# Performance work log

Hardware: AMD Instinct MI355X
Metric: run time of the kernel (lower is better)

The kernel has to match this reference:

```python
"""Hybrid HGRN2 / chunked spatial-gating-MLP decoder trunk: one inference step for two request groups.

Layer i uses token mixer (i mod 2): even layers run an HGRN2 gated linear recurrence with
state expansion, odd layers run a causal chunked gMLP spatial-gating unit over 128-position
chunks. Every layer's token mixer is followed by a dense SwiGLU FFN. Both sub-layers use
DeepNorm post-normalisation: x <- LayerNorm(ALPHA * x + sublayer(x)).

Inputs:
  x_prompt   (BATCH, SEQ, D_MODEL)          new sequences, positions 0..SEQ-1
  x_sample   (DEC_BATCH, DEC_SEQ, D_MODEL)  new tokens at positions PAST_LEN..PAST_LEN+DEC_SEQ-1
  state_hgrn (N_A_LAYERS, DEC_BATCH, H_A, DK_A, DV_A)  recurrent matrix state of each HGRN2 layer
  weights: see setup_inputs()

Returns (y_prompt, y_sample, hgrn_state_prompt, hgrn_state_sample, chunk_v_prompt, chunk_v_sample):
  y_prompt          (BATCH, SEQ, D_MODEL)
  y_sample          (DEC_BATCH, DEC_SEQ, D_MODEL)
  hgrn_state_prompt (N_A_LAYERS, BATCH, H_A, DK_A, DV_A)      state after position SEQ-1
  hgrn_state_sample (N_A_LAYERS, DEC_BATCH, H_A, DK_A, DV_A)  state after position PAST_LEN+DEC_SEQ-1
  chunk_v_prompt    (N_B_LAYERS, BATCH, min(SEQ, CHUNK_B), D_INNER_B)  normalised v rows of the last prompt chunk
  chunk_v_sample    (N_B_LAYERS, DEC_BATCH, DEC_SEQ, D_INNER_B)        normalised v rows of the newly opened chunk
"""
import math
import jax, jax.numpy as jnp
from jax import lax

D_MODEL = 1024
BATCH = 8
SEQ = 2048
DEPTH = 4
DEC_BATCH = 128
DEC_SEQ = 1

N_MIXERS = 2
N_A_LAYERS = (DEPTH + 1) // 2
N_B_LAYERS = DEPTH // 2
DK_A = 128
H_A = D_MODEL // DK_A
DV_A = D_MODEL // H_A
CHUNK_A = 32
CHUNK_B = 128
D_INNER_B = D_MODEL
G_B = 8
DG_B = D_INNER_B // G_B
D_FF = -(-(8 * D_MODEL) // (3 * 256)) * 256
ALPHA = (2 * DEPTH) ** 0.25
BETA = (8 * DEPTH) ** -0.25
LN_EPS = 1e-5
RMS_EPS = 1e-6


def layer_norm(x, g, b):
    xf = x.astype(jnp.float32)
    mu = jnp.mean(xf, axis=-1, keepdims=True)
    var = jnp.mean(jnp.square(xf - mu), axis=-1, keepdims=True)
    return ((xf - mu) * lax.rsqrt(var + LN_EPS) * g + b).astype(x.dtype)


def rms_norm(x, g):
    xf = x.astype(jnp.float32)
    return xf * lax.rsqrt(jnp.mean(jnp.square(xf), axis=-1, keepdims=True) + RMS_EPS) * g


def hgrn2_recurrence(q, k, v, logf, s0):
    """S_t = diag(f_t) S_{t-1} + k_t v_t^T, o_t = S_t^T q_t, evaluated chunkwise (exact per token).
    q, k, logf: (B, L, H, DK) float32; v: (B, L, H, DV); s0: (B, H, DK, DV)."""
    b, L, h, dk = q.shape
    dv = v.shape[-1]
    c = math.gcd(L, CHUNK_A)
    n = L // c

    def to_chunks(a):
        return a.reshape(b, n, c, h, a.shape[-1]).transpose(1, 0, 3, 2, 4)

    causal = jnp.tril(jnp.ones((c, c), dtype=bool))[:, :, None]

    def step(s, blk):
        qb, kb, vb, gb = blk
        g = jnp.cumsum(gb, axis=2)
        o_inter = jnp.einsum("bhtk,bhkv->bhtv", qb * jnp.exp(g), s)
        diff = g[:, :, :, None, :] - g[:, :, None, :, :]
        decay = jnp.exp(jnp.where(causal, diff, -jnp.inf))
        a = jnp.einsum("bhtk,bhsk,bhtsk->bhts", qb, kb, decay)
        o_intra = jnp.einsum("bhts,bhsv->bhtv", a, vb)
        g_end = g[:, :, -1:, :]
        s_new = jnp.exp(g_end[:, :, 0, :, None]) * s + jnp.einsum(
            "bhsk,bhsv->bhkv", kb * jnp.exp(g_end - g), vb)
        return s_new, o_inter + o_intra

    s_fin, o = lax.scan(step, s0, (to_chunks(q), to_chunks(k), to_chunks(v), to_chunks(logf)))
    o = o.transpose(1, 0, 3, 2, 4).reshape(b, L, h, dv)
    return o, s_fin


def hgrn2_mixer(x, lower_bound, w_in, norm_g, w_out, s0):
    """HGRN2 token mixer. x: (B, L, D); lower_bound: (H_A*DK_A,); s0: (B, H_A, DK_A, DV_A)."""
    b, L, _ = x.shape
    dq = H_A * DK_A
    proj = (x @ w_in).astype(jnp.float32)
    q_raw, f_raw, i_raw, g_raw = jnp.split(proj, [dq, 2 * dq, 2 * dq + H_A * DV_A], axis=-1)
    q = jax.nn.silu(q_raw).reshape(b, L, H_A, DK_A) * (DK_A ** -0.5)
    f = lower_bound + (1.0 - lower_bound) * jax.nn.sigmoid(f_raw)
    k = (1.0 - f).reshape(b, L, H_A, DK_A)
    logf = jnp.log(f).reshape(b, L, H_A, DK_A)
    v = i_raw.reshape(b, L, H_A, DV_A)
    o, s_fin = hgrn2_recurrence(q, k, v, logf, s0.astype(jnp.float32))
    o = rms_norm(o, norm_g) * jax.nn.silu(g_raw).reshape(b, L, H_A, DV_A)
    y = o.reshape(b, L, H_A * DV_A).astype(x.dtype) @ w_out
    return y, s_fin


def chunk_mlp(x, w_in, ln_g, ln_b, w_s, b_s, w_out):
    """Causal chunked spatial gating: u * (tril(W_s) v + b) per 128-position chunk and channel group.
    x: (B, L, D) with L a multiple of CHUNK_B or L <= CHUNK_B (chunk starts at a 128-aligned position)."""
    b, L, _ = x.shape
    hdn = jax.nn.gelu(x @ w_in, approximate=False)
    u, v = jnp.split(hdn, 2, axis=-1)
    v = layer_norm(v, ln_g, ln_b)
    c = min(L, CHUNK_B)
    n = L // c
    w = jnp.tril(w_s[:, :c, :c])
    bias = b_s[:, :c].T[None, None, :, :, None]
    mixed = jnp.einsum("gts,bnsgd->bntgd", w, v.reshape(b, n, c, G_B, DG_B)) + bias
    y = (u * mixed.reshape(b, L, D_INNER_B)).astype(x.dtype) @ w_out
    return y, v[:, L - c:]


def swiglu_ffn(x, w_in, w_out):
    gate, up = jnp.split(x @ w_in, 2, axis=-1)
    return (jax.nn.silu(gate) * up) @ w_out


def setup_inputs(seed: int = 0) -> dict:
    key = jax.random.key(seed)
    ks = jax.random.split(key, 19)
    f32 = jnp.float32

    def nrm(k, shape, scale):
        return jax.random.normal(k, shape, f32) * scale

    return {
        "x_prompt": nrm(ks[0], (BATCH, SEQ, D_MODEL), 1.0),
        "x_sample": nrm(ks[1], (DEC_BATCH, DEC_SEQ, D_MODEL), 1.0),
        "state_hgrn": nrm(ks[2], (N_A_LAYERS, DEC_BATCH, H_A, DK_A, DV_A), 0.5),
        "ln_mix_g": 1.0 + nrm(ks[3], (DEPTH, D_MODEL), 0.05),
        "ln_mix_b": nrm(ks[4], (DEPTH, D_MODEL), 0.05),
        "ln_ffn_g": 1.0 + nrm(ks[5], (DEPTH, D_MODEL), 0.05),
        "ln_ffn_b": nrm(ks[6], (DEPTH, D_MODEL), 0.05),
        "a_lb_raw": nrm(ks[7], (DEPTH, H_A * DK_A), 0.5),
        "a_w_in": nrm(ks[8], (N_A_LAYERS, D_MODEL, 2 * H_A * DK_A + 2 * H_A * DV_A), D_MODEL ** -0.5),
        "a_norm_g": 1.0 + nrm(ks[9], (N_A_LAYERS, DV_A), 0.05),
        "a_w_out": nrm(ks[10], (N_A_LAYERS, H_A * DV_A, D_MODEL), BETA * (H_A * DV_A) ** -0.5),
        "b_w_in": nrm(ks[11], (N_B_LAYERS, D_MODEL, 2 * D_INNER_B), D_MODEL ** -0.5),
        "b_ln_g": 1.0 + nrm(ks[12], (N_B_LAYERS, D_INNER_B), 0.05),
        "b_ln_b": nrm(ks[13], (N_B_LAYERS, D_INNER_B), 0.05),
        "b_w_s": nrm(ks[14], (N_B_LAYERS, G_B, CHUNK_B, CHUNK_B), CHUNK_B ** -0.5),
        "b_bias_s": 1.0 + nrm(ks[15], (N_B_LAYERS, G_B, CHUNK_B), 0.1),
        "b_w_out": nrm(ks[16], (N_B_LAYERS, D_INNER_B, D_MODEL), BETA * D_INNER_B ** -0.5),
        "ffn_w_in": nrm(ks[17], (DEPTH, D_MODEL, 2 * D_FF), D_MODEL ** -0.5),
        "ffn_w_out": nrm(ks[18], (DEPTH, D_FF, D_MODEL), BETA * D_FF ** -0.5),
    }


def reference(x_prompt, x_sample, state_hgrn, ln_mix_g, ln_mix_b, ln_ffn_g, ln_ffn_b,
              a_lb_raw, a_w_in, a_norm_g, a_w_out, b_w_in, b_ln_g, b_ln_b, b_w_s, b_bias_s,
              b_w_out, ffn_w_in, ffn_w_out):
    p = jax.nn.softmax(a_lb_raw.astype(jnp.float32), axis=0)
    lower_bounds = jnp.cumsum(p, axis=0) - p[0]

    def trunk(x, hgrn_init):
        hgrn_out, v_out = [], []
        for layer in range(DEPTH):
            j = layer // N_MIXERS
            if layer % N_MIXERS == 0:
                h, s = hgrn2_mixer(x, lower_bounds[layer], a_w_in[j], a_norm_g[j], a_w_out[j], hgrn_init[j])
                hgrn_out.append(s.astype(state_hgrn.dtype))
            else:
                h, v_rows = chunk_mlp(x, b_w_in[j], b_ln_g[j], b_ln_b[j], b_w_s[j], b_bias_s[j], b_w_out[j])
                v_out.append(v_rows)
            x = layer_norm(ALPHA * x + h, ln_mix_g[layer], ln_mix_b[layer])
            x = layer_norm(ALPHA * x + swiglu_ffn(x, ffn_w_in[layer], ffn_w_out[layer]),
                           ln_ffn_g[layer], ln_ffn_b[layer])
        return x, jnp.stack(hgrn_out), jnp.stack(v_out)

    prompt_init = jnp.zeros((N_A_LAYERS, x_prompt.shape[0], H_A, DK_A, DV_A), jnp.float32)
    y_prompt, hgrn_state_prompt, chunk_v_prompt = trunk(x_prompt, prompt_init)
    y_sample, hgrn_state_sample, chunk_v_sample = trunk(x_sample, state_hgrn)
    return (y_prompt, y_sample, hgrn_state_prompt, hgrn_state_sample, chunk_v_prompt, chunk_v_sample)
```

## Files before the change

kernel.hip:

```cpp
#include <hip/hip_runtime.h>
#include <hip/hip_cooperative_groups.h>
#include <cstdio>
namespace cg = cooperative_groups;

typedef unsigned short bf16_t;
typedef short bf16x8 __attribute__((ext_vector_type(8)));
typedef float f32x4 __attribute__((ext_vector_type(4)));
typedef float f32x2 __attribute__((ext_vector_type(2)));

constexpr int P = 16384, SR = 128, MT = P + SR, D = 1024, DFF = 2816;
constexpr float ALPHA = 1.681792830507429f;
constexpr float LN_EPS = 1e-5f, RMS_EPS = 1e-6f;
constexpr int LDS_BYTES = 131072 + 64 + 2048;

constexpr size_t al256(size_t x) { return (x + 255) & ~(size_t)255; }
constexpr size_t SZ_ACT = (size_t)MT * D * 2;
constexpr size_t OFF_WT_A_IN = 0;
constexpr size_t OFF_WT_A_OUT = OFF_WT_A_IN + (size_t)2 * 4096 * 1024 * 2;
constexpr size_t OFF_WT_B_IN = OFF_WT_A_OUT + (size_t)2 * 1024 * 1024 * 2;
constexpr size_t OFF_WT_B_OUT = OFF_WT_B_IN + (size_t)2 * 2048 * 1024 * 2;
constexpr size_t OFF_WT_F_IN = OFF_WT_B_OUT + (size_t)2 * 1024 * 1024 * 2;
constexpr size_t OFF_WT_F_OUT = OFF_WT_F_IN + (size_t)4 * 5632 * 1024 * 2;
constexpr size_t OFF_C1_A = OFF_WT_F_OUT + (size_t)4 * 1024 * 2816 * 2;
constexpr size_t OFF_C2_A = OFF_C1_A + 2 * 4096 * 4;
// ... 349 lines not shown
                const int c4 = jj * 4; f32x4 ga = (f32x4){0.f, 0.f, 0.f, 0.f}, ua = ga;
#pragma unroll
                for (int w = 0; w < 8; ++w) { ga += *(const f32x4*)(red + ((w * 2 + 0) * 32 + rr) * 32 + c4); ua += *(const f32x4*)(red + ((w * 2 + 1) * 32 + rr) * 32 + c4); }
                epi_quad2(e, row, lcol + c4, ga, ua, mu, rstd, pva, pvb, pvx, pvy);
            }
        } else {
            const int t = jj >> 3, c4 = (jj & 7) * 4; f32x4 v = (f32x4){0.f, 0.f, 0.f, 0.f};
#pragma unroll
            for (int w = 0; w < 8; ++w) v += *(const f32x4*)(red + ((w * 2 + t) * 32 + rr) * 32 + c4);
            const f32x4 r = epi_quad<KIND>(e, row, ecol, v, mu, rstd, pva, pvb, pvx);
            if constexpr (KIND == 1 || KIND == 3) {
                float s = (r[0] + r[1]) + (r[2] + r[3]), q = (r[0] * r[0] + r[1] * r[1]) + (r[2] * r[2] + r[3] * r[3]);
                s += __shfl_xor(s, 1); s += __shfl_xor(s, 2); s += __shfl_xor(s, 4); s += __shfl_xor(s, 8);
                q += __shfl_xor(q, 1); q += __shfl_xor(q, 2); q += __shfl_xor(q, 4); q += __shfl_xor(q, 8);
                if (jj == 0 && (KIND == 1 || cu >= 16)) e.opart[(size_t)row * 16 + (cu & 15)] = make_float2(s, q);
            }
        }
        __syncthreads();
    }
}

template <int KIND> __device__ __forceinline__ void run_gemm(unsigned char* shm, const pg8::Gemm& g, const Epi& e) {
    pg8::StaticOrder S; S.init(g.M, g.N, (int)gridDim.x, (int)blockIdx.x);
    BigEpi<KIND> E{e};
    if (e.stat) {
        const int c = (int)blockIdx.x, pm = 8 * (c & 7) + ((c >> 3) & 7);
        if (threadIdx.x < 256) { float mu, rstd; rowstat_full(e.stat, pm * 256 + (int)threadIdx.x, mu, rstd); ((float2*)(shm + TAB_OFF))[threadIdx.x] = make_float2(mu, rstd); }
        __syncthreads();
    }
    pg8::gemm_phase((PG8_LAS unsigned char*)shm, g, S, E);
    __syncthreads();
    small_gemm<KIND>(shm, g.A, g.Bt, g.N, g.K, e);
}

struct MatDesc { const float* src; bf16_t* dst; int K, N; const float* gain; const float* bias; float* c1; float* c2; int swiglu; };
__device__ __forceinline__ int mat_tiles(int id) { return id < 2 ? 64 : id < 4 ? 16 : id < 6 ? 32 : id < 8 ? 16 : id < 12 ? 88 : 16; }
__device__ __forceinline__ void get_mat(const Params& p, int id, MatDesc& m) {
    unsigned char* ws = p.ws; m.gain = nullptr; m.bias = nullptr; m.c1 = nullptr; m.c2 = nullptr; m.swiglu = 0;
    if (id < 2) { const int j = id; m.src = p.in[8] + (size_t)j * 1024 * 4096; m.dst = (bf16_t*)(ws + OFF_WT_A_IN) + (size_t)j * 4096 * 1024; m.K = 1024; m.N = 4096;
        if (j > 0) { m.gain = p.in[5] + (2 * j - 1) * 1024; m.bias = p.in[6] + (2 * j - 1) * 1024; }
        m.c1 = (float*)(ws + OFF_C1_A) + j * 4096; m.c2 = (float*)(ws + OFF_C2_A) + j * 4096; }
    else if (id < 4) { const int j = id - 2; m.src = p.in[10] + (size_t)j * 1024 * 1024; m.dst = (bf16_t*)(ws + OFF_WT_A_OUT) + (size_t)j * 1024 * 1024; m.K = 1024; m.N = 1024; }
    else if (id < 6) { const int j = id - 4; m.src = p.in[11] + (size_t)j * 1024 * 2048; m.dst = (bf16_t*)(ws + OFF_WT_B_IN) + (size_t)j * 2048 * 1024; m.K = 1024; m.N = 2048;
        m.gain = p.in[5] + (2 * j) * 1024; m.bias = p.in[6] + (2 * j) * 1024;
        m.c1 = (float*)(ws + OFF_C1_B) + j * 2048; m.c2 = (float*)(ws + OFF_C2_B) + j * 2048; }
    else if (id < 8) { const int j = id - 6; m.src = p.in[16] + (size_t)j * 1024 * 1024; m.dst = (bf16_t*)(ws + OFF_WT_B_OUT) + (size_t)j * 1024 * 1024; m.K = 1024; m.N = 1024; }
    else if (id < 12) { const int l = id - 8; m.src = p.in[17] + (size_t)l * 1024 * 5632; m.dst = (bf16_t*)(ws + OFF_WT_F_IN) + (size_t)l * 5632 * 1024; m.K = 1024; m.N = 5632;
        m.gain = p.in[3] + l * 1024; m.bias = p.in[4] + l * 1024;
        m.c1 = (float*)(ws + OFF_C1_F) + l * 5632; m.c2 = (float*)(ws + OFF_C2_F) + l * 5632; m.swiglu = 1; }
    else { const int l = id - 12; m.src = p.in[18] + (size_t)l * 2816 * 1024; m.dst = (bf16_t*)(ws + OFF_WT_F_OUT) + (size_t)l * 1024 * 2816; m.K = 2816; m.N = 1024; }
}
__device__ __forceinline__ void phase_prep(const Params& p, unsigned char* shm) {
    int tid_ = threadIdx.x; asm volatile("" : "+v"(tid_)); const int tid = tid_;
    unsigned short* tile = (unsigned short*)shm;
    float* red = (float*)(shm + 64 * 264 * 2);
    for (int task = blockIdx.x; task < 672; task += gridDim.x) {
        int id = 0, t = task; while (t >= mat_tiles(id)) { t -= mat_tiles(id); ++id; }
        MatDesc m; get_mat(p, id, m);
        const int n0 = t * 64;
        int nd0 = n0;
        if (m.swiglu) { const int c = n0 < 2816 ? n0 : n0 - 2816; nd0 = (c >> 7) * 256 + (c & 127) + (n0 < 2816 ? 0 : 128); }
        const int kk = tid >> 4, n4 = (tid & 15) * 4;
        float c1a[4] = {0.f, 0.f, 0.f, 0.f}, c2a[4] = {0.f, 0.f, 0.f, 0.f};
        float4 wq[8]; float gq[8], bq[8];
#pragma unroll
        for (int p8 = 0; p8 < 8; ++p8) { const int k = p8 * 32 + kk; wq[p8] = *(const float4*)(m.src + (size_t)k * m.N + n0 + n4); gq[p8] = m.gain ? m.gain[k] : 1.0f; bq[p8] = m.bias ? m.bias[k] : 0.0f; }
        for (int k0 = 0; k0 < m.K; k0 += 256) {
#pragma unroll
            for (int p8 = 0; p8 < 8; ++p8) {
                const float wv[4] = {wq[p8].x, wq[p8].y, wq[p8].z, wq[p8].w};
#pragma unroll
                for (int i = 0; i < 4; ++i) { const unsigned short r = f2bf(wv[i] * gq[p8]); tile[(n4 + i) * 264 + p8 * 32 + kk] = r; c1a[i] += bf2f(r); c2a[i] += bq[p8] * wv[i]; }
            }
            if (k0 + 256 < m.K) {
#pragma unroll
                for (int p8 = 0; p8 < 8; ++p8) { const int k = k0 + 256 + p8 * 32 + kk; wq[p8] = *(const float4*)(m.src + (size_t)k * m.N + n0 + n4); gq[p8] = m.gain ? m.gain[k] : 1.0f; bq[p8] = m.bias ? m.bias[k] : 0.0f; }
            }
            asm volatile("s_waitcnt lgkmcnt(0)" ::: "memory"); __builtin_amdgcn_s_barrier(); asm volatile("" ::: "memory");
            const int n = tid >> 3, cl = n & 31, nrow = (n & 32) + 16 * ((cl >> 2) & 1) + 4 * (cl >> 3) + (cl & 3);
#pragma unroll
            for (int p2 = 0; p2 < 4; ++p2) { const int k8 = (tid & 7) * 8 + p2 * 64; const uint4 v = *(const uint4*)&tile[n * 264 + k8]; *(uint4*)(m.dst + (size_t)(nd0 + nrow) * m.K + k0 + k8) = v; }
            asm volatile("s_waitcnt lgkmcnt(0)" ::: "memory"); __builtin_amdgcn_s_barrier(); asm volatile("" ::: "memory");
        }
        if (m.c1) {
#pragma unroll
            for (int i = 0; i < 4; ++i) { red[(0 * 32 + kk) * 64 + n4 + i] = c1a[i]; red[(1 * 32 + kk) * 64 + n4 + i] = c2a[i]; }
            __syncthreads();
            if (tid < 128) { const int which = tid >> 6, n = tid & 63; float s = 0.f; for (int k2 = 0; k2 < 32; ++k2) s += red[(which * 32 + k2) * 64 + n]; (which ? m.c2 : m.c1)[nd0 + n] = s; }
            __syncthreads();
        }
    }
    bf16_t* X0 = (bf16_t*)(p.ws + OFF_X0);
    for (size_t i = (size_t)blockIdx.x * 512 + tid; i < (size_t)MT * 256; i += (size_t)gridDim.x * 512) {
        const size_t e0 = i * 4; const float* src = e0 < (size_t)P * D ? p.in[0] + e0 : p.in[1] + (e0 - (size_t)P * D);
        st_bf4(X0 + e0, *(const f32x4*)src);
    }
    if (blockIdx.x == 0) {
        float* LB = (float*)(p.ws + OFF_LB);
        for (int c = tid; c < 1024; c += 512) {
            const float r0 = p.in[7][c], r1 = p.in[7][1024 + c], r2 = p.in[7][2048 + c], r3 = p.in[7][3072 + c];
            const float mx = fmaxf(fmaxf(r0, r1), fmaxf(r2, r3));
            const float e0 = expf(r0 - mx), e1 = expf(r1 - mx), e2 = expf(r2 - mx), e3 = expf(r3 - mx);
            LB[c] = 0.f; LB[1024 + c] = (e1 + e2) / (e0 + e1 + e2 + e3);
            float* ONES = (float*)(p.ws + OFF_ONES); ONES[c] = 1.0f; ONES[1024 + c] = 0.0f;
        }
    }
}

__device__ __forceinline__ void unpack8(const uint4 r, float* d) {
    *(float4*)d = make_float4(bf2f(r.x & 0xffffu), bf2f(r.x >> 16), bf2f(r.y & 0xffffu), bf2f(r.y >> 16));
    *(float4*)(d + 4) = make_float4(bf2f(r.z & 0xffffu), bf2f(r.z >> 16), bf2f(r.w & 0xffffu), bf2f(r.w >> 16));
}
__device__ __forceinline__ void phase_hgrn_pre(const Params& p, unsigned char* shm) {
    bf16_t* RAWq = (bf16_t*)shm;
    bf16_t* RAWk = RAWq + 64 * 128;
    bf16_t* Qm = RAWk + 64 * 128;
    bf16_t* Km = Qm + 64 * 136;
    bf16_t* KmT = Km + 64 * 136;
    bf16_t* AmL = KmT + 128 * 72;
    float* tot = (float*)(AmL + 64 * 72);
    bf16_t* Q = (bf16_t*)(p.ws + OFF_Q); const bf16_t* Kb = (const bf16_t*)(p.ws + OFF_K); bf16_t* KT = (bf16_t*)(p.ws + OFF_ZMIX); float* EV = (float*)(p.ws + OFF_STM);
    bf16_t* AM = (bf16_t*)(p.ws + OFF_AM);
    int tid_ = threadIdx.x; asm volatile("" : "+v"(tid_));
    const int tid = tid_, tq = tid >> 7, kcol = tid & 127, lt = tid >> 3, lseg = (tid & 7) * 16, wid = tid >> 6, lane = tid & 63, fr = lane & 15, fq = lane >> 4;
#define PRE_BAR() do { asm volatile("s_waitcnt lgkmcnt(0)" ::: "memory"); __builtin_amdgcn_s_barrier(); asm volatile("" ::: "memory"); } while (0)
    uint4 nq0, nq1, nk0, nk1;
    { const int it0 = (int)blockIdx.x, c0 = it0 & 31, h0 = (it0 >> 5) & 7, b0 = it0 >> 8; const size_t g0 = (size_t)(b0 * 2048 + c0 * 64 + lt) * 1024 + h0 * 128 + lseg;
      nq0 = *(const uint4*)(Q + g0); nq1 = *(const uint4*)(Q + g0 + 8); nk0 = *(const uint4*)(Kb + g0); nk1 = *(const uint4*)(Kb + g0 + 8); }
    for (int item = blockIdx.x; item < 2048; item += gridDim.x) {
        const int c = item & 31, h = (item >> 5) & 7, b = item >> 8;
        const size_t goff = (size_t)(b * 2048 + c * 64 + lt) * 1024 + h * 128 + lseg;
        *(uint4*)(RAWq + lt * 128 + lseg) = nq0; *(uint4*)(RAWq + lt * 128 + lseg + 8) = nq1;
        *(uint4*)(RAWk + lt * 128 + lseg) = nk0; *(uint4*)(RAWk + lt * 128 + lseg + 8) = nk1;
        { const int itn = item + (int)gridDim.x;
          if (itn < 2048) { const int cn = itn & 31, hn = (itn >> 5) & 7, bn = itn >> 8; const size_t gn = (size_t)(bn * 2048 + cn * 64 + lt) * 1024 + hn * 128 + lseg;
            nq0 = *(const uint4*)(Q + gn); nq1 = *(const uint4*)(Q + gn + 8); nk0 = *(const uint4*)(Kb + gn); nk1 = *(const uint4*)(Kb + gn + 8); } }
        PRE_BAR();
        float lf[16], kv[16]; float cs = 0.f;
#pragma unroll
        for (int i = 0; i < 16; ++i) { kv[i] = bf2f(RAWk[(16 * tq + i) * 128 + kcol]); lf[i] = __builtin_amdgcn_logf(fmaxf(1.0f - kv[i], 1e-6f)); cs += lf[i]; }
        tot[tq * 128 + kcol] = cs;
        PRE_BAR();
        {
            const float t0 = tot[kcol], t1 = tot[128 + kcol], t2 = tot[256 + kcol], t3 = tot[384 + kcol];
            float g = (tq > 0 ? t0 : 0.f) + (tq > 1 ? t1 : 0.f) + (tq > 2 ? t2 : 0.f);
            const float gmid = t0 + t1;
            if (tq == 0) { float* ev = EV + (size_t)(b * 32 + c) * 1024 + h * 128 + kcol; ev[0] = __builtin_amdgcn_exp2f(gmid); ev[262144] = __builtin_amdgcn_exp2f(t2 + t3); }
            unsigned kmt[8];
#pragma unroll
            for (int i = 0; i < 16; i += 2) {
                const int t = 16 * tq + i;
                const float ga = g + lf[i], gb = ga + lf[i + 1]; g = gb;
                const float qa = bf2f(RAWq[t * 128 + kcol]), qb = bf2f(RAWq[(t + 1) * 128 + kcol]);
                const unsigned pq = cvt_pk_bf16(qa * __builtin_amdgcn_exp2f(fminf(ga - gmid, 126.f)), qb * __builtin_amdgcn_exp2f(fminf(gb - gmid, 126.f)));
                const unsigned pk = cvt_pk_bf16(kv[i] * __builtin_amdgcn_exp2f(fminf(gmid - ga, 126.f)), kv[i + 1] * __builtin_amdgcn_exp2f(fminf(gmid - gb, 126.f)));
                Qm[t * 136 + kcol] = (bf16_t)(pq & 0xffffu); Qm[(t + 1) * 136 + kcol] = (bf16_t)(pq >> 16);
                Km[t * 136 + kcol] = (bf16_t)(pk & 0xffffu); Km[(t + 1) * 136 + kcol] = (bf16_t)(pk >> 16);
                kmt[i >> 1] = pk;
            }
            *(uint4*)(KmT + kcol * 72 + 16 * tq) = make_uint4(kmt[0], kmt[1], kmt[2], kmt[3]);
            *(uint4*)(KmT + kcol * 72 + 16 * tq + 8) = make_uint4(kmt[4], kmt[5], kmt[6], kmt[7]);
        }
        PRE_BAR();
#pragma unroll
        for (int hf = 0; hf < 2; ++hf) {
            const int idx = wid + 8 * hf, tt = idx >> 2, st = idx & 3;
            f32x4 a = (f32x4){0.f, 0.f, 0.f, 0.f};
            if (st <= tt) {
#pragma unroll
                for (int k4 = 0; k4 < 4; ++k4) {
                    const bf16x8 X = *(const bf16x8*)(Km + (16 * st + fr) * 136 + 32 * k4 + 8 * fq), Y = *(const bf16x8*)(Qm + (16 * tt + fr) * 136 + 32 * k4 + 8 * fq);
                    a = __builtin_amdgcn_mfma_f32_16x16x32_bf16(X, Y, a, 0, 0, 0);
                }
            }
            const int t = 16 * tt + fr;
#pragma unroll
            for (int r = 0; r < 4; ++r) if (16 * st + 4 * fq + r > t) a[r] = 0.f;
            st_bf4(AmL + t * 72 + 16 * st + 4 * fq, a);
        }
        PRE_BAR();
        *(uint4*)(Q + goff) = *(const uint4*)(Qm + lt * 136 + lseg); *(uint4*)(Q + goff + 8) = *(const uint4*)(Qm + lt * 136 + lseg + 8);
        { const int kk = tid >> 2, sg = (tid & 3) * 16; bf16_t* dst = KT + (size_t)item * 8192 + kk * 64 + sg;
          *(uint4*)dst = *(const uint4*)(KmT + kk * 72 + sg); *(uint4*)(dst + 8) = *(const uint4*)(KmT + kk * 72 + sg + 8); }
        *(uint4*)(AM + (size_t)item * 4096 + lt * 64 + (tid & 7) * 8) = *(const uint4*)(AmL + lt * 72 + (tid & 7) * 8);
        PRE_BAR();
    }
#undef PRE_BAR
}
__device__ __forceinline__ void phase_hgrn_prompt(const Params& p, unsigned char* shm, int j) {
    constexpr int SET = 64 * 136 + 128 * 72 + 64 * 72 + 32 * 72 + 32 * 136;
    const bf16_t* Q = (const bf16_t*)(p.ws + OFF_Q); const bf16_t* Vb = (const bf16_t*)(p.ws + OFF_V);
    const bf16_t* KT = (const bf16_t*)(p.ws + OFF_ZMIX); const float* EV = (const float*)(p.ws + OFF_STM); const bf16_t* AM = (const bf16_t*)(p.ws + OFF_AM);
    float* ORAW = (float*)(p.ws + OFF_H);
    int tid_ = threadIdx.x; asm volatile("" : "+v"(tid_));
    const int tid = tid_, wid = tid >> 6, lane = tid & 63, fr = lane & 15, fq = lane >> 4;
    const int lt = tid >> 3, lseg = (tid & 7) * 16, kk = tid >> 2, sg = (tid & 3) * 16, ks4 = 16 * wid + 4 * fq;
    for (int task = blockIdx.x; task < 256; task += gridDim.x) {
        const int bh = (task & 7) * 8 + (task >> 5), vq = (task >> 3) & 3, b = bh >> 3, h = bh & 7, rowbase = b * 2048;
        f32x4 S[2]; S[0] = (f32x4){0.f, 0.f, 0.f, 0.f}; S[1] = S[0];
        uint4 RA_q0, RA_q1, RA_t0, RA_t1, RA_a, RA_v = make_uint4(0, 0, 0, 0), RB_q0, RB_q1, RB_t0, RB_t1, RB_a, RB_v = make_uint4(0, 0, 0, 0);
        f32x4 RA_em, RA_ee, RB_em, RB_ee;
#define HG_LOAD(cc, R) do { \
            const size_t off = (size_t)(rowbase + (cc) * 64 + lt) * 1024 + h * 128 + lseg; \
            R##_q0 = *(const uint4*)(Q + off); R##_q1 = *(const uint4*)(Q + off + 8); \
            const bf16_t* kt = KT + (size_t)(bh * 32 + (cc)) * 8192 + kk * 64 + sg; R##_t0 = *(const uint4*)kt; R##_t1 = *(const uint4*)(kt + 8); \
            R##_a = *(const uint4*)(AM + (size_t)(bh * 32 + (cc)) * 4096 + lt * 64 + (tid & 7) * 8); \
            if (tid < 256) R##_v = *(const uint4*)(Vb + (size_t)(rowbase + (cc) * 64 + (tid >> 2)) * 1024 + h * 128 + vq * 32 + (tid & 3) * 8); \
            const float* ev = EV + (size_t)(b * 32 + (cc)) * 1024 + h * 128 + ks4; R##_em = *(const f32x4*)ev; R##_ee = *(const f32x4*)(ev + 262144); \
} while (0)
#define HG_BODY(c, R) do { \
            bf16_t* Qm = (bf16_t*)shm + ((c) & 1) * SET; bf16_t* KmT = Qm + 64 * 136; bf16_t* Am = KmT + 128 * 72; bf16_t* VT = Am + 64 * 72; bf16_t* SpT = VT + 32 * 72; \
            *(uint4*)(Qm + lt * 136 + lseg) = R##_q0; *(uint4*)(Qm + lt * 136 + lseg + 8) = R##_q1; \
            *(uint4*)(KmT + kk * 72 + sg) = R##_t0; *(uint4*)(KmT + kk * 72 + sg + 8) = R##_t1; \
            *(uint4*)(Am + lt * 72 + (tid & 7) * 8) = R##_a; \
            if (tid < 256) { const int t = tid >> 2, c8 = (tid & 3) * 8; const unsigned w[4] = {R##_v.x, R##_v.y, R##_v.z, R##_v.w}; \
_Pragma("unroll") \
                for (int i = 0; i < 4; ++i) { VT[(c8 + 2 * i) * 72 + t] = (bf16_t)(w[i] & 0xffffu); VT[(c8 + 2 * i + 1) * 72 + t] = (bf16_t)(w[i] >> 16); } } \
            const f32x4 e_mid = R##_em, e_em = R##_ee, e_end = R##_em * R##_ee; \
_Pragma("unroll") \
            for (int it = 0; it < 2; ++it) { \
                st_bf4(SpT + (16 * it + fr) * 136 + ks4, e_mid * S[it]); } \
            asm volatile("s_waitcnt lgkmcnt(0)" ::: "memory"); __builtin_amdgcn_s_barrier(); asm volatile("" ::: "memory"); \
            if ((c) + 2 < 32) HG_LOAD(((c)) + 2, R); \
              \
            const int it = wid >> 2, tt = wid & 3; \
            bf16x8 YQ[4], XO[4], XS0[2], XS1[2], YS[2], YA[2]; \
_Pragma("unroll") \
            for (int k4 = 0; k4 < 4; ++k4) { \
                YQ[k4] = *(const bf16x8*)(Qm + (16 * tt + fr) * 136 + 32 * k4 + 8 * fq); XO[k4] = *(const bf16x8*)(SpT + (16 * it + fr) * 136 + 32 * k4 + 8 * fq); } \
_Pragma("unroll") \
            for (int k2 = 0; k2 < 2; ++k2) { XS0[k2] = *(const bf16x8*)(VT + (fr) * 72 + 32 * k2 + 8 * fq); XS1[k2] = *(const bf16x8*)(VT + (16 + fr) * 72 + 32 * k2 + 8 * fq); \
                YS[k2] = *(const bf16x8*)(KmT + (16 * wid + fr) * 72 + 32 * k2 + 8 * fq); YA[k2] = *(const bf16x8*)(Am + (16 * tt + fr) * 72 + 32 * k2 + 8 * fq); } \
            f32x4 o = (f32x4){0.f, 0.f, 0.f, 0.f}, d0 = o, d1 = o; \
_Pragma("unroll") \
            for (int k4 = 0; k4 < 4; ++k4) { \
                o = __builtin_amdgcn_mfma_f32_16x16x32_bf16(XO[k4], YQ[k4], o, 0, 0, 0); \
                if (k4 < 2) { d0 = __builtin_amdgcn_mfma_f32_16x16x32_bf16(YS[k4], XS0[k4], d0, 0, 0, 0); d1 = __builtin_amdgcn_mfma_f32_16x16x32_bf16(YS[k4], XS1[k4], d1, 0, 0, 0); \
                              o = __builtin_amdgcn_mfma_f32_16x16x32_bf16(it ? XS1[k4] : XS0[k4], YA[k4], o, 0, 0, 0); } } \
            S[0] = S[0] * e_end + d0 * e_em; S[1] = S[1] * e_end + d1 * e_em; \
            *(f32x4*)(ORAW + (size_t)(rowbase + (c) * 64 + 16 * tt + fr) * 1024 + h * 128 + vq * 32 + 16 * it + 4 * fq) = o; \
} while (0)
        HG_LOAD(0, RA); HG_LOAD(1, RB);
#pragma nounroll
        for (int c = 0; c < 32; c += 2) { const int c1 = c + 1; HG_BODY(c, RA); HG_BODY(c1, RB); }
#undef HG_LOAD
#undef HG_BODY
        float* so = p.out + OUT_HSP + ((size_t)((j * 8 + b) * 8 + h) * 128) * 128;
#pragma unroll
        for (int i2 = 0; i2 < 2; ++i2)
#pragma unroll
            for (int r = 0; r < 4; ++r) so[(size_t)(ks4 + r) * 128 + vq * 32 + 16 * i2 + fr] = S[i2][r];
        __syncthreads();
    }
}
__device__ __forceinline__ void phase_hgrn_sample(const Params& p, unsigned char* shm, int j) {
    float* qs = (float*)shm; float* ks = qs + 128; float* red = ks + 128; float* ssq = red + 16 * 128;
    const bf16_t* Q = (const bf16_t*)(p.ws + OFF_Q); const bf16_t* Kb = (const bf16_t*)(p.ws + OFF_K); const bf16_t* Vb = (const bf16_t*)(p.ws + OFF_V); const bf16_t* G = (const bf16_t*)(p.ws + OFF_G);
    bf16_t* O = (bf16_t*)(p.ws + OFF_O);
    int tid_ = threadIdx.x; asm volatile("" : "+v"(tid_));
    const int tid = tid_, c4 = (tid & 31) * 4, kr = tid >> 5;
    for (int task = blockIdx.x; task < 1024; task += gridDim.x) {
        const int b = task >> 3, h = task & 7; const size_t rowoff = (size_t)(P + b) * 1024 + h * 128;
        if (tid < 128) { qs[tid] = bf2f(Q[rowoff + tid]); ks[tid] = bf2f(Kb[rowoff + tid]); }
        const f32x4 v4 = ld_bf4(Vb + rowoff + c4);
        __syncthreads();
        const float* Sin = p.in[2] + ((size_t)(j * 128 + b) * 8 + h) * 16384; float* Sout = p.out + OUT_HSS + ((size_t)(j * 128 + b) * 8 + h) * 16384;
        f32x4 o4 = (f32x4){0.f, 0.f, 0.f, 0.f};
#pragma unroll
        for (int i = 0; i < 8; ++i) { const int k = kr + 16 * i; f32x4 s = *(const f32x4*)(Sin + k * 128 + c4); s = s + (v4 - s) * ks[k]; *(f32x4*)(Sout + k * 128 + c4) = s; o4 += s * qs[k]; }
        *(f32x4*)(red + kr * 128 + c4) = o4;
        __syncthreads();
        float o = 0.f;
        if (tid < 128) {
#pragma unroll
            for (int r = 0; r < 16; ++r) o += red[r * 128 + tid];
            float ss = o * o;
#pragma unroll
            for (int off = 1; off < 64; off <<= 1) ss += __shfl_xor(ss, off);
            if ((tid & 63) == 0) ssq[tid >> 6] = ss;
        }
        __syncthreads();
        if (tid < 128) {
            const float r = rsqrtf((ssq[0] + ssq[1]) * (1.0f / 128.0f) + RMS_EPS);
            O[rowoff + tid] = f2bf(o * r * p.in[9][j * 128 + tid] * bf2f(G[rowoff + tid]));
        }
        __syncthreads();
    }
}
__device__ __forceinline__ void phase_rms(const Params& p, int j) {
    const float* ORAW = (const float*)(p.ws + OFF_H); const bf16_t* G = (const bf16_t*)(p.ws + OFF_G); bf16_t* O = (bf16_t*)(p.ws + OFF_O);
    int tid_ = threadIdx.x; asm volatile("" : "+v"(tid_)); const int tid = tid_;
    const f32x4 ng = *(const f32x4*)(p.in[9] + j * 128 + (tid & 31) * 4);
    for (int it = blockIdx.x; it < P * 8 / 16; it += gridDim.x) {
        const int pair = it * 16 + (tid >> 5), row = pair >> 3, h = pair & 7; const size_t off = (size_t)row * 1024 + h * 128 + (tid & 31) * 4;
        const f32x4 o4 = *(const f32x4*)(ORAW + off);
        float ss = (o4[0] * o4[0] + o4[1] * o4[1]) + (o4[2] * o4[2] + o4[3] * o4[3]);
#pragma unroll
        for (int o = 1; o < 32; o <<= 1) ss += __shfl_xor(ss, o);
        const float r = rsqrtf(ss * (1.0f / 128.0f) + RMS_EPS);
        st_bf4(O + off, o4 * r * ng * ld_bf4(G + off));
    }
}

__device__ __forceinline__ void phase_spatial(const Params& p, unsigned char* shm, int jb) {
    bf16_t* vnT = (bf16_t*)shm;
    float2* st = (float2*)(shm + 128 * 136 * 2);
    const bf16_t* U = (const bf16_t*)(p.ws + OFF_Q); const bf16_t* Vb = (const bf16_t*)(p.ws + OFF_K); bf16_t* O = (bf16_t*)(p.ws + OFF_O);
    const float2* STV = (const float2*)(p.ws + OFF_STV);
    const float* lng = p.in[12] + jb * 1024; const float* lnb = p.in[13] + jb * 1024; const float* wsp = p.in[14] + (size_t)jb * 8 * 128 * 128; const float* bsp = p.in[15] + jb * 8 * 128;
    float* cvp = p.out + OUT_CVP + (size_t)jb * 8 * 128 * 1024;
    int tid_ = threadIdx.x; asm volatile("" : "+v"(tid_));
    const int tid = tid_, wid = tid >> 6, lane = tid & 63, fr = lane & 15, fq = lane >> 4;
    for (int task = blockIdx.x; task < 256; task += gridDim.x) {
        const int gh = task & 1, cn = task >> 1, b = cn >> 4, n = cn & 15, r0 = b * 2048 + n * 128;
        if (tid < 128) { float mu, rstd; rowstat_full(STV, r0 + tid, mu, rstd); st[tid] = make_float2(mu, rstd); }
        __syncthreads();
        for (int gi = 0; gi < 4; ++gi) {
            const int g = gh * 4 + gi, c0 = g * 128;
            for (int item = tid; item < 1024; item += 512) {
                const int c = (item & 63) * 2, s8 = (item >> 6) * 8;
                const float g0 = lng[c0 + c], g1 = lng[c0 + c + 1], b0 = lnb[c0 + c], b1 = lnb[c0 + c + 1];
                unsigned w0[4], w1[4];
#pragma unroll
                for (int s2 = 0; s2 < 4; ++s2) {
                    float a0[2], a1[2];
#pragma unroll
                    for (int e = 0; e < 2; ++e) {
                        const int s = s8 + s2 * 2 + e; const unsigned vv = *(const unsigned*)(Vb + (size_t)(r0 + s) * 1024 + c0 + c); const float2 ms = st[s];
                        a0[e] = (bf2f(vv & 0xffffu) - ms.x) * ms.y * g0 + b0; a1[e] = (bf2f(vv >> 16) - ms.x) * ms.y * g1 + b1;
                        if (n == 15) *(float2*)(cvp + ((size_t)(b * 128 + s)) * 1024 + c0 + c) = make_float2(a0[e], a1[e]);
                    }
                    w0[s2] = cvt_pk_bf16(a0[0], a0[1]); w1[s2] = cvt_pk_bf16(a1[0], a1[1]);
                }
                *(uint4*)(vnT + c * 136 + s8) = make_uint4(w0[0], w0[1], w0[2], w0[3]);
                *(uint4*)(vnT + (c + 1) * 136 + s8) = make_uint4(w1[0], w1[1], w1[2], w1[3]);
            }
            __syncthreads();
            const int t = 16 * wid + fr;
            f32x4 acc[8];
#pragma unroll
            for (int ct = 0; ct < 8; ++ct) acc[ct] = (f32x4){0.f, 0.f, 0.f, 0.f};
            for (int ks = 0; ks <= (wid >> 1); ++ks) {
                const float* wp = wsp + ((size_t)g * 128 + t) * 128 + 32 * ks + 8 * fq;
                const float4 wa = *(const float4*)wp, wb = *(const float4*)(wp + 4);
                const float wv[8] = {wa.x, wa.y, wa.z, wa.w, wb.x, wb.y, wb.z, wb.w};
                const int sb = 32 * ks + 8 * fq;
                bf16x8 af;
#pragma unroll
                for (int i = 0; i < 8; ++i) af[i] = (short)f2bf((sb + i) <= t ? wv[i] : 0.f);
#pragma unroll
                for (int ct = 0; ct < 8; ++ct) {
                    const bf16x8 bfv = *(const bf16x8*)(vnT + (16 * ct + fr) * 136 + 32 * ks + 8 * fq);
                    acc[ct] = __builtin_amdgcn_mfma_f32_16x16x32_bf16(bfv, af, acc[ct], 0, 0, 0);
                }
            }
            const float bias = bsp[g * 128 + t];
#pragma unroll
            for (int ct = 0; ct < 8; ++ct) {
                const size_t off = (size_t)(r0 + t) * 1024 + c0 + 16 * ct + 4 * fq;
                st_bf4(O + off, ld_bf4(U + off) * (acc[ct] + bias));
            }
            __syncthreads();
        }
    }
    if (blockIdx.x < SR) {
        const int i = blockIdx.x, row = P + i; float mu, rstd; rowstat_full(STV, row, mu, rstd);
        float* cvs = p.out + OUT_CVS + (size_t)jb * 128 * 1024 + (size_t)i * 1024;
        const int c = tid * 2, g = c >> 7;
        const unsigned vv = *(const unsigned*)(Vb + (size_t)row * 1024 + c), uu = *(const unsigned*)(U + (size_t)row * 1024 + c);
        const float n0 = (bf2f(vv & 0xffffu) - mu) * rstd * lng[c] + lnb[c], n1 = (bf2f(vv >> 16) - mu) * rstd * lng[c + 1] + lnb[c + 1];
        *(float2*)(cvs + c) = make_float2(n0, n1);
        const float w00 = wsp[(size_t)g * 128 * 128], bb = bsp[g * 128];
        *(unsigned*)(O + (size_t)row * 1024 + c) = cvt_pk_bf16(bf2f(uu & 0xffffu) * (w00 * n0 + bb), bf2f(uu >> 16) * (w00 * n1 + bb));
    }
}

__device__ __forceinline__ void phase_ln_mat(const Params& p, size_t zoff, size_t stoff, const float* g, const float* bb, int nb) {
    const bf16_t* Z = (const bf16_t*)(p.ws + zoff); const float2* ST = (const float2*)(p.ws + stoff); bf16_t* X = (bf16_t*)(p.ws + OFF_X0);
    int tid_ = threadIdx.x; asm volatile("" : "+v"(tid_));
    const int tid = tid_, wid = tid >> 6, lane = tid & 63, bi = (int)gridDim.x - 1 - (int)blockIdx.x;
    if (bi >= nb) return;
    const int c0 = lane * 8;
    const f32x4 g0 = *(const f32x4*)(g + c0), g1 = *(const f32x4*)(g + c0 + 4), g2 = *(const f32x4*)(g + 512 + c0), g3 = *(const f32x4*)(g + 512 + c0 + 4);
    const f32x4 b0 = *(const f32x4*)(bb + c0), b1 = *(const f32x4*)(bb + c0 + 4), b2 = *(const f32x4*)(bb + 512 + c0), b3 = *(const f32x4*)(bb + 512 + c0 + 4);
    for (int row0 = (bi * 8 + wid) * 2; row0 < MT; row0 += nb * 16) {
        float2 pr[2]; uint4 za[2], zb[2];
#pragma unroll
        for (int r = 0; r < 2; ++r) { const int row = row0 + r;
            pr[r] = ST[(size_t)row * 16 + (lane & 15)]; za[r] = *(const uint4*)(Z + (size_t)row * 1024 + c0); zb[r] = *(const uint4*)(Z + (size_t)row * 1024 + 512 + c0); }
#pragma unroll
        for (int r = 0; r < 2; ++r) { const int row = row0 + r;
            float s = pr[r].x, q = pr[r].y;
#pragma unroll
            for (int o = 1; o < 16; o <<= 1) { s += __shfl_xor(s, o); q += __shfl_xor(q, o); }
            float mu, rstd; stat_finish(s, q, mu, rstd);
            const f32x4 z0 = (f32x4){bf2f(za[r].x & 0xffffu), bf2f(za[r].x >> 16), bf2f(za[r].y & 0xffffu), bf2f(za[r].y >> 16)}, z1 = (f32x4){bf2f(za[r].z & 0xffffu), bf2f(za[r].z >> 16), bf2f(za[r].w & 0xffffu), bf2f(za[r].w >> 16)};
            const f32x4 z2 = (f32x4){bf2f(zb[r].x & 0xffffu), bf2f(zb[r].x >> 16), bf2f(zb[r].y & 0xffffu), bf2f(zb[r].y >> 16)}, z3 = (f32x4){bf2f(zb[r].z & 0xffffu), bf2f(zb[r].z >> 16), bf2f(zb[r].w & 0xffffu), bf2f(zb[r].w >> 16)};
            const f32x4 x0 = (z0 - mu) * rstd * g0 + b0, x1 = (z1 - mu) * rstd * g1 + b1, x2 = (z2 - mu) * rstd * g2 + b2, x3 = (z3 - mu) * rstd * g3 + b3;
            uint4 w0, w1; w0.x = cvt_pk_bf16(x0[0], x0[1]); w0.y = cvt_pk_bf16(x0[2], x0[3]); w0.z = cvt_pk_bf16(x1[0], x1[1]); w0.w = cvt_pk_bf16(x1[2], x1[3]);
            w1.x = cvt_pk_bf16(x2[0], x2[1]); w1.y = cvt_pk_bf16(x2[2], x2[3]); w1.z = cvt_pk_bf16(x3[0], x3[1]); w1.w = cvt_pk_bf16(x3[2], x3[3]);
            *(uint4*)(X + (size_t)row * 1024 + c0) = w0; *(uint4*)(X + (size_t)row * 1024 + 512 + c0) = w1;
        }
    }
}

__device__ __forceinline__ void phase_final(const Params& p) {
    const bf16_t* Z = (const bf16_t*)(p.ws + OFF_ZFFN); const float2* STF = (const float2*)(p.ws + OFF_STF);
    const float* g = p.in[5] + 3 * 1024; const float* bb = p.in[6] + 3 * 1024;
    int tid_ = threadIdx.x; asm volatile("" : "+v"(tid_));
    const int tid = tid_, wid = tid >> 6, lane = tid & 63;
    for (int row = blockIdx.x * 8 + wid; row < MT; row += gridDim.x * 8) {
        float s = 0.f, q = 0.f;
        if (lane < 16) { const float2 pr = STF[(size_t)row * 16 + lane]; s = pr.x; q = pr.y; }
#pragma unroll
        for (int o = 1; o < 16; o <<= 1) { s += __shfl_xor(s, o); q += __shfl_xor(q, o); }
        s = __shfl(s, 0); q = __shfl(q, 0);
        float mu, rstd; stat_finish(s, q, mu, rstd);
#pragma unroll
        for (int hf = 0; hf < 2; ++hf) {
            const int c = hf * 512 + lane * 8; const uint4 z8 = *(const uint4*)(Z + (size_t)row * 1024 + c);
            const f32x4 za = (f32x4){bf2f(z8.x & 0xffffu), bf2f(z8.x >> 16), bf2f(z8.y & 0xffffu), bf2f(z8.y >> 16)}, zb = (f32x4){bf2f(z8.z & 0xffffu), bf2f(z8.z >> 16), bf2f(z8.w & 0xffffu), bf2f(z8.w >> 16)};
            float* o = p.out + (size_t)row * 1024 + c;
            *(f32x4*)o = (za - mu) * rstd * *(const f32x4*)(g + c) + *(const f32x4*)(bb + c);
            *(f32x4*)(o + 4) = (zb - mu) * rstd * *(const f32x4*)(g + c + 4) + *(const f32x4*)(bb + c + 4);
        }
    }
}

#define XB_TMO      128
#define XB_XCNT(j)  (256  + 64 * (j))
#define XB_XSUB(j)  (1280 + 64 * (j))
#define XB_XGEN(j)  (2304 + 64 * (j))
#define XB_TOP      3328
#define XB_TOPGEN   3392
#define XCD_BAR_WORDS 3456
#define XB_SPIN_CAP (1u << 18)

__device__ __forceinline__ unsigned xb_ld(unsigned* p)              { return __hip_atomic_load(p, __ATOMIC_RELAXED, __HIP_MEMORY_SCOPE_AGENT); }
__device__ __forceinline__ unsigned xb_add(unsigned* p, unsigned v) { return __hip_atomic_fetch_add(p, v, __ATOMIC_RELAXED, __HIP_MEMORY_SCOPE_AGENT); }
__device__ __forceinline__ unsigned xb_xcc_id() { return (unsigned)__builtin_amdgcn_s_getreg((3 << 11) | 20) & 0xFu; }
#define XB_SPIN(cond, bar) do { unsigned _sp = 0; while (cond) { __builtin_amdgcn_s_sleep(1); \
    if ((++_sp & 255u) == 0u) { if (xb_ld(&(bar)[XB_TMO])) break; if (_sp > XB_SPIN_CAP) { atomicAdd(&(bar)[XB_TMO], 1u); break; } } } } while (0)

struct XcdBarrier {
    unsigned* bar; unsigned x;
    volatile PG8_LAS unsigned* st;
};

__device__ __forceinline__ XcdBarrier xcd_barrier_post(unsigned* bar, volatile PG8_LAS unsigned* st) {
    XcdBarrier b; b.bar = bar; b.x = xb_xcc_id(); b.st = st;
    if (threadIdx.x == 0) (void)xb_add(&bar[XB_XCNT(b.x)], 1u);
    return b;
}
__device__ __forceinline__ void xcd_barrier_complete(unsigned* bar, unsigned x, unsigned& nloc, unsigned& nx) {
    const unsigned G = gridDim.x * gridDim.y * gridDim.z;
    unsigned sum, cnt, mine, sp = 0u;
    for (;;) {
        sum = 0u; cnt = 0u; mine = 0u;
#pragma unroll
        for (unsigned j = 0; j < 16; ++j) { const unsigned c = xb_ld(&bar[XB_XCNT(j)]); sum += c; cnt += (c > 0u) ? 1u : 0u; mine = (j == x) ? c : mine; }
        if (sum == G) break;
        __builtin_amdgcn_s_sleep(1);
        if ((++sp & 255u) == 0u) { if (xb_ld(&bar[XB_TMO])) break; if (sp > XB_SPIN_CAP) { atomicAdd(&bar[XB_TMO], 1u); break; } }
    }
    nloc = mine > 0u ? mine : 1u; nx = cnt > 0u ? cnt : 1u;
}

__device__ __forceinline__ void xcd_barrier(const XcdBarrier& b) {
    asm volatile("s_waitcnt vmcnt(0)" ::: "memory");
    __syncthreads();
    if (threadIdx.x == 0) {
        unsigned* bar = b.bar;
        __builtin_amdgcn_s_waitcnt(0);
        unsigned nloc = b.st[0], nx = b.st[1];
        if (nloc == 0u) { xcd_barrier_complete(bar, b.x, nloc, nx); b.st[0] = nloc; b.st[1] = nx; }
        const unsigned old = xb_add(&bar[XB_XSUB(b.x)], 1u);
        const unsigned gen = old / nloc;
        if (old + 1u == (gen + 1u) * nloc) {
            __builtin_amdgcn_fence(__ATOMIC_RELEASE, "agent");
            asm volatile("s_waitcnt vmcnt(0)" ::: "memory");
            const unsigned og = xb_add(&bar[XB_TOP], 1u);
            const unsigned tg = og / nx;
            if (og + 1u == (tg + 1u) * nx) xb_add(&bar[XB_TOPGEN], 1u);
            else XB_SPIN(xb_ld(&bar[XB_TOPGEN]) == tg, bar);
            __builtin_amdgcn_fence(__ATOMIC_ACQUIRE, "agent");
            xb_add(&bar[XB_XGEN(b.x)], 1u);
            asm volatile("s_waitcnt vmcnt(0)" ::: "memory");
        } else {
            XB_SPIN(xb_ld(&bar[XB_XGEN(b.x)]) == gen, bar);
            __builtin_amdgcn_fence(__ATOMIC_ACQUIRE, "agent");
            asm volatile("s_waitcnt vmcnt(0)" ::: "memory");
        }
    }
    __syncthreads();
}

__global__ void __launch_bounds__(512, 2) hgrn2_chunkmlp_mega(Params p) {
    extern __shared__ __attribute__((aligned(16))) unsigned char shm[];
    cg::grid_group grid = cg::this_grid();
#define WSL(name) unsigned char* name = p.ws; asm volatile("" : "+s"(name))
    unsigned* xb_st = (unsigned*)(shm + 131072);
    if (threadIdx.x < 2) xb_st[threadIdx.x] = 0u;
    if (p.out == nullptr) grid.sync();
    const XcdBarrier xbar = xcd_barrier_post((unsigned*)(p.ws + OFF_BAR), (volatile PG8_LAS unsigned*)xb_st);
    phase_prep(p, shm);
    xcd_barrier(xbar);
#define GRID_SYNC() xcd_barrier(xbar)
#pragma nounroll
    for (int l = 0; l < 4; ++l) {
        const int j = l >> 1;
        if ((l & 1) == 0) {
            WSL(ws);
            pg8::Gemm g; g.A = (const bf16_t*)(ws + (l == 0 ? OFF_X0 : OFF_ZFFN)); g.Bt = (const bf16_t*)(ws + OFF_WT_A_IN) + (size_t)j * 4096 * 1024; g.M = P; g.N = 4096; g.K = 1024;
            Epi e{}; e.stat = l == 0 ? nullptr : (const float2*)(ws + OFF_STF); e.a = (const float*)(ws + OFF_C1_A) + j * 4096; e.b = (const float*)(ws + OFF_C2_A) + j * 4096;
            e.o = (bf16_t*)(ws + OFF_Q); e.x = (const float*)(ws + OFF_LB) + j * 1024;
            run_gemm<0>(shm, g, e);
            GRID_SYNC();
            phase_hgrn_pre(p, shm);
            GRID_SYNC();
            phase_hgrn_prompt(p, shm, j);
            phase_hgrn_sample(p, shm, j);
            GRID_SYNC();
            phase_rms(p, j);
            GRID_SYNC();
        } else {
            WSL(ws);
            pg8::Gemm g; g.A = (const bf16_t*)(ws + OFF_ZFFN); g.Bt = (const bf16_t*)(ws + OFF_WT_B_IN) + (size_t)j * 2048 * 1024; g.M = P; g.N = 2048; g.K = 1024;
            Epi e{}; e.stat = (const float2*)(ws + OFF_STF); e.a = (const float*)(ws + OFF_C1_B) + j * 2048; e.b = (const float*)(ws + OFF_C2_B) + j * 2048;
            e.o = (bf16_t*)(ws + OFF_Q); e.opart = (float2*)(ws + OFF_STV);
            run_gemm<3>(shm, g, e);
            GRID_SYNC();
            phase_spatial(p, shm, j);
            GRID_SYNC();
        }
#pragma nounroll
        for (int r = 0; r < 2; ++r) {
            if (r == 1) {
                WSL(ws);
                pg8::Gemm g; g.A = (const bf16_t*)(ws + OFF_ZMIX); g.Bt = (const bf16_t*)(ws + OFF_WT_F_IN) + (size_t)l * 5632 * 1024; g.M = P; g.N = 5632; g.K = 1024;
                Epi e{}; e.stat = (const float2*)(ws + OFF_STM); e.a = (const float*)(ws + OFF_C1_F) + l * 5632; e.b = (const float*)(ws + OFF_C2_F) + l * 5632; e.o = (bf16_t*)(ws + OFF_H);
                run_gemm<2>(shm, g, e);
                GRID_SYNC();
            }
            WSL(ws);
            pg8::Gemm g; Epi e{}; g.M = P; g.N = 1024;
            if (r == 0) {
                g.A = (const bf16_t*)(ws + OFF_O); g.Bt = (const bf16_t*)(ws + ((l & 1) ? OFF_WT_B_OUT : OFF_WT_A_OUT)) + (size_t)j * 1024 * 1024; g.K = 1024;
                if (l == 0) { e.x = ws + OFF_X0; e.a = (const float*)(ws + OFF_ONES); e.b = (const float*)(ws + OFF_ONES) + 1024; }
                else { e.x = ws + OFF_ZFFN; e.stat = (const float2*)(ws + OFF_STF); e.a = p.in[5] + (l - 1) * 1024; e.b = p.in[6] + (l - 1) * 1024; }
                e.o = (bf16_t*)(ws + OFF_ZMIX); e.opart = (float2*)(ws + OFF_STM);
            } else {
                g.A = (const bf16_t*)(ws + OFF_H); g.Bt = (const bf16_t*)(ws + OFF_WT_F_OUT) + (size_t)l * 1024 * 2816; g.K = 2816;
                e.x = ws + OFF_ZMIX; e.stat = (const float2*)(ws + OFF_STM); e.a = p.in[3] + l * 1024; e.b = p.in[4] + l * 1024;
                e.o = (bf16_t*)(ws + OFF_ZFFN); e.opart = (float2*)(ws + OFF_STF);
            }
            run_gemm<1>(shm, g, e);
            GRID_SYNC();
        }
    }
    phase_final(p);
}

extern "C" void kernel_launch(void* const* d_in, const int* in_sizes, int n_in, void* d_out, int out_size, void* d_ws, size_t ws_size, hipStream_t stream) {
    static int grid = 0;
    if (grid == 0) {
        if (n_in != 19 || ws_size < WS_END) { fprintf(stderr, "kernel_launch: need 19 inputs and %zu bytes of workspace (got %d, %zu)\n", (size_t)WS_END, n_in, ws_size); grid = -1; return; }
        int dev = 0, cus = 0, per_cu = 0;
        hipGetDevice(&dev); hipDeviceGetAttribute(&cus, hipDeviceAttributeMultiprocessorCount, dev);
        if (hipFuncSetAttribute((const void*)hgrn2_chunkmlp_mega, hipFuncAttributeMaxDynamicSharedMemorySize, LDS_BYTES) != hipSuccess) { fprintf(stderr, "kernel_launch: hipFuncSetAttribute failed\n"); grid = -1; return; }
        if (hipOccupancyMaxActiveBlocksPerMultiprocessor(&per_cu, (const void*)hgrn2_chunkmlp_mega, 512, LDS_BYTES) != hipSuccess || per_cu < 1) { fprintf(stderr, "kernel_launch: occupancy query says %d blocks per CU\n", per_cu); grid = -1; return; }
        grid = cus;
        if (grid != 256) { fprintf(stderr, "kernel_launch: built for a 256-CU device (got %d CUs)\n", cus); grid = -1; return; }
    }
    if (grid < 0) return;
    Params p{};
    for (int i = 0; i < 19; ++i) p.in[i] = (const float*)d_in[i];
    p.out = (float*)d_out; p.ws = (unsigned char*)d_ws;
    void* args[] = {&p};
    if (hipMemsetAsync((char*)d_ws + OFF_BAR, 0, 16384, stream) != hipSuccess) { fprintf(stderr, "kernel_launch: hipMemsetAsync of the barrier words failed\n"); return; }
    hipError_t e = hipLaunchCooperativeKernel((void*)hgrn2_chunkmlp_mega, dim3(grid), dim3(512), args, LDS_BYTES, stream);
    if (e != hipSuccess) fprintf(stderr, "cooperative launch failed: %s (grid %d)\n", hipGetErrorString(e), grid);
}
```

Before: 2.512 ms.

## Software-pipeline V loads and prefetch weights/U in spatial gating phase

Restructures the chunked spatial-gating phase so that the V rows for the next 128-column group are loaded into registers while the current group is normalised and multiplied. The spatial weights and U gate values are also loaded up front, before the barrier. Full __syncthreads are replaced by a lighter barrier that waits only on LDS counters. The goal is to hide global-memory latency behind LDS staging and MFMA work, at the cost of more registers and a possible loss of occupancy.

```diff
diff --git a/kernel.hip b/kernel.hip
--- a/kernel.hip
+++ b/kernel.hip
@@ -675,6 +675,7 @@
     }
 }
 
+#define SP_BAR() do { asm volatile("s_waitcnt lgkmcnt(0)" ::: "memory"); __builtin_amdgcn_s_barrier(); asm volatile("" ::: "memory"); } while (0)
 __device__ __forceinline__ void phase_spatial(const Params& p, unsigned char* shm, int jb) {
     bf16_t* vnT = (bf16_t*)shm;
     float2* st = (float2*)(shm + 128 * 136 * 2);
@@ -688,52 +689,74 @@
         const int gh = task & 1, cn = task >> 1, b = cn >> 4, n = cn & 15, r0 = b * 2048 + n * 128;
         if (tid < 128) { float mu, rstd; rowstat_full(STV, r0 + tid, mu, rstd); st[tid] = make_float2(mu, rstd); }
         __syncthreads();
+        const int ic = (tid & 63) * 2, is8 = (tid >> 6) * 8;
+        const int t = 16 * wid + fr;
+        unsigned vcur[2][8], vnxt[2][8];
+#pragma unroll
+        for (int h2 = 0; h2 < 2; ++h2)
+#pragma unroll
+            for (int s = 0; s < 8; ++s) { vcur[h2][s] = *(const unsigned*)(Vb + (size_t)(r0 + is8 + 64 * h2 + s) * 1024 + gh * 512 + ic); vnxt[h2][s] = 0u; }
         for (int gi = 0; gi < 4; ++gi) {
             const int g = gh * 4 + gi, c0 = g * 128;
-            for (int item = tid; item < 1024; item += 512) {
-                const int c = (item & 63) * 2, s8 = (item >> 6) * 8;
-                const float g0 = lng[c0 + c], g1 = lng[c0 + c + 1], b0 = lnb[c0 + c], b1 = lnb[c0 + c + 1];
+            float4 wa[4], wb[4]; uint2 ureg[8];
+#pragma unroll
+            for (int ks = 0; ks < 4; ++ks) { const float* wp = wsp + ((size_t)g * 128 + t) * 128 + 32 * ks + 8 * fq; wa[ks] = *(const float4*)wp; wb[ks] = *(const float4*)(wp + 4); }
+#pragma unroll
+            for (int ct = 0; ct < 8; ++ct) ureg[ct] = *(const uint2*)(U + (size_t)(r0 + t) * 1024 + c0 + 16 * ct + 4 * fq);
+            const float bias = bsp[g * 128 + t];
+            if (gi < 3) {
+#pragma unroll
+                for (int h2 = 0; h2 < 2; ++h2)
+#pragma unroll
+                    for (int s = 0; s < 8; ++s) vnxt[h2][s] = *(const unsigned*)(Vb + (size_t)(r0 + is8 + 64 * h2 + s) * 1024 + c0 + 128 + ic);
+            }
+            { const float g0 = lng[c0 + ic], g1 = lng[c0 + ic + 1], b0 = lnb[c0 + ic], b1 = lnb[c0 + ic + 1];
+#pragma unroll
+              for (int h2 = 0; h2 < 2; ++h2) {
                 unsigned w0[4], w1[4];
 #pragma unroll
                 for (int s2 = 0; s2 < 4; ++s2) {
                     float a0[2], a1[2];
 #pragma unroll
                     for (int e = 0; e < 2; ++e) {
-                        const int s = s8 + s2 * 2 + e; const unsigned vv = *(const unsigned*)(Vb + (size_t)(r0 + s) * 1024 + c0 + c); const float2 ms = st[s];
+                        const int s = is8 + 64 * h2 + s2 * 2 + e; const unsigned vv = vcur[h2][s2 * 2 + e]; const float2 ms = st[s];
                         a0[e] = (bf2f(vv & 0xffffu) - ms.x) * ms.y * g0 + b0; a1[e] = (bf2f(vv >> 16) - ms.x) * ms.y * g1 + b1;
-                        if (n == 15) *(float2*)(cvp + ((size_t)(b * 128 + s)) * 1024 + c0 + c) = make_float2(a0[e], a1[e]);
+                        if (n == 15) *(float2*)(cvp + ((size_t)(b * 128 + s)) * 1024 + c0 + ic) = make_float2(a0[e], a1[e]);
                     }
                     w0[s2] = cvt_pk_bf16(a0[0], a0[1]); w1[s2] = cvt_pk_bf16(a1[0], a1[1]);
                 }
-                *(uint4*)(vnT + c * 136 + s8) = make_uint4(w0[0], w0[1], w0[2], w0[3]);
-                *(uint4*)(vnT + (c + 1) * 136 + s8) = make_uint4(w1[0], w1[1], w1[2], w1[3]);
-            }
-            __syncthreads();
-            const int t = 16 * wid + fr;
+                *(uint4*)(vnT + ic * 136 + is8 + 64 * h2) = make_uint4(w0[0], w0[1], w0[2], w0[3]);
+                *(uint4*)(vnT + (ic + 1) * 136 + is8 + 64 * h2) = make_uint4(w1[0], w1[1], w1[2], w1[3]);
+              } }
+            SP_BAR();
             f32x4 acc[8];
 #pragma unroll
             for (int ct = 0; ct < 8; ++ct) acc[ct] = (f32x4){0.f, 0.f, 0.f, 0.f};
-            for (int ks = 0; ks <= (wid >> 1); ++ks) {
-                const float* wp = wsp + ((size_t)g * 128 + t) * 128 + 32 * ks + 8 * fq;
-                const float4 wa = *(const float4*)wp, wb = *(const float4*)(wp + 4);
-                const float wv[8] = {wa.x, wa.y, wa.z, wa.w, wb.x, wb.y, wb.z, wb.w};
-                const int sb = 32 * ks + 8 * fq;
-                bf16x8 af;
-#pragma unroll
-                for (int i = 0; i < 8; ++i) af[i] = (short)f2bf((sb + i) <= t ? wv[i] : 0.f);
-#pragma unroll
-                for (int ct = 0; ct < 8; ++ct) {
-                    const bf16x8 bfv = *(const bf16x8*)(vnT + (16 * ct + fr) * 136 + 32 * ks + 8 * fq);
-                    acc[ct] = __builtin_amdgcn_mfma_f32_16x16x32_bf16(bfv, af, acc[ct], 0, 0, 0);
+#pragma unroll
+            for (int ks = 0; ks < 4; ++ks) {
+                if (ks <= (wid >> 1)) {
+                    const float wv[8] = {wa[ks].x, wa[ks].y, wa[ks].z, wa[ks].w, wb[ks].x, wb[ks].y, wb[ks].z, wb[ks].w};
+                    const int sb = 32 * ks + 8 * fq;
+                    bf16x8 af;
+#pragma unroll
+                    for (int i = 0; i < 8; ++i) af[i] = (short)f2bf((sb + i) <= t ? wv[i] : 0.f);
+#pragma unroll
+                    for (int ct = 0; ct < 8; ++ct) {
+                        const bf16x8 bfv = *(const bf16x8*)(vnT + (16 * ct + fr) * 136 + 32 * ks + 8 * fq);
+                        acc[ct] = __builtin_amdgcn_mfma_f32_16x16x32_bf16(bfv, af, acc[ct], 0, 0, 0);
+                    }
                 }
             }
-            const float bias = bsp[g * 128 + t];
 #pragma unroll
             for (int ct = 0; ct < 8; ++ct) {
-                const size_t off = (size_t)(r0 + t) * 1024 + c0 + 16 * ct + 4 * fq;
-                st_bf4(O + off, ld_bf4(U + off) * (acc[ct] + bias));
-            }
-            __syncthreads();
+                const uint2 uw = ureg[ct]; const f32x4 uf = (f32x4){bf2f(uw.x & 0xffffu), bf2f(uw.x >> 16), bf2f(uw.y & 0xffffu), bf2f(uw.y >> 16)};
+                st_bf4(O + (size_t)(r0 + t) * 1024 + c0 + 16 * ct + 4 * fq, uf * (acc[ct] + bias));
+            }
+            SP_BAR();
+#pragma unroll
+            for (int h2 = 0; h2 < 2; ++h2)
+#pragma unroll
+                for (int s = 0; s < 8; ++s) vcur[h2][s] = vnxt[h2][s];
         }
     }
     if (blockIdx.x < SR) {
```

Result: no change. 2.473 ms (-1.6%).
